# Kernel tuning notes

Hardware: AMD Instinct MI355X
Metric: run time of the kernel (lower is better)

## Reference

```python
"""Hybrid autoregressive decoder trunk of DEPTH layers with parallel head groups (Hymba-style).

Each layer:
  adaLN: (shift, scale, gate) x 2 = silu(c) @ W_ada + b_ada          c: (BATCH, D_MODEL)
  mixer sub-layer: h = RMSNorm(x) * (1 + scale_a) + shift_a
    one combined input projection h @ W_in, columns partitioned into
      GLA group  : q, k, v, output gate, low-rank decay input  (4 heads, dk=64, dv=128)
      MLA group  : q latent, kv latent, shared rotary key        (4 heads, nope=128, rope=64, v=128)
    GLA: gated linear attention with data-dependent diagonal decay, chunked (chunk 64), head RMSNorm + swish gate
    MLA: low-rank q / kv compression with latent RMSNorm, decoupled rotary key shared over heads,
         per-head QK RMSNorm, causal softmax attention swept in 128-query blocks
    concat [GLA heads | MLA heads] -> one output projection; x += gate_a * out
  channel sub-layer: h = RMSNorm(x) * (1 + scale_f) + shift_f; x += gate_f * (relu(h W1)^2 W2)
Inputs: x (BATCH, SEQ, D_MODEL) f32, c (BATCH, D_MODEL) f32, positions (BATCH, SEQ) int32,
        per-layer weights stacked on a leading DEPTH axis.
Output: (BATCH, SEQ, D_MODEL).
"""
import jax, jax.numpy as jnp
from jax import lax

D_MODEL = 1024
BATCH = 4
SEQ = 8192
DEPTH = 2

GLA_HEADS = 4
GLA_DK = 64
GLA_DV = 128
GLA_GATE_RANK = 16
GLA_TAU = 16.0
GLA_CHUNK = 64
MLA_HEADS = 4
MLA_NOPE = 128
MLA_ROPE = 64
MLA_V = 128
MLA_Q_RANK = 256
MLA_KV_RANK = 128
ROPE_THETA = 10000.0
ATTN_BLOCK = 128
D_GLA = GLA_HEADS * GLA_DV
D_MLA = MLA_HEADS * MLA_V
D_MIX = D_GLA + D_MLA
D_FF = 4 * D_MODEL
N_MOD = 6
RMS_EPS = 1e-6
IN_SIZES = (GLA_HEADS * GLA_DK, GLA_HEADS * GLA_DK, D_GLA, D_GLA, GLA_GATE_RANK,
            MLA_Q_RANK, MLA_KV_RANK, MLA_ROPE)
D_IN = sum(IN_SIZES)


def split_cols(t, sizes):
    idx = []
    acc = 0
    for s in sizes[:-1]:
        acc += s
        idx.append(acc)
    return jnp.split(t, idx, axis=-1)


def rms_norm(x, gain=None):
    xf = x.astype(jnp.float32)
    y = xf * lax.rsqrt(jnp.mean(xf * xf, axis=-1, keepdims=True) + RMS_EPS)
    if gain is not None:
        y = y * gain.astype(jnp.float32)
    return y.astype(x.dtype)


def rope_tables(positions):
    inv_freq = ROPE_THETA ** (-jnp.arange(0, MLA_ROPE, 2, dtype=jnp.float32) / MLA_ROPE)
    ang = positions.astype(jnp.float32)[..., None] * inv_freq
    return jnp.cos(ang), jnp.sin(ang)


def apply_rope(t, cos, sin):
    t = t.astype(jnp.float32)
    half = t.shape[-1] // 2
    t1, t2 = t[..., :half], t[..., half:]
    return jnp.concatenate([t1 * cos - t2 * sin, t2 * cos + t1 * sin], axis=-1)


def gla_chunked(q, k, v, log_a):
    """Causal gated linear attention. q, k, log_a: (B, S, H, dk); v: (B, S, H, dv).
    S_t = diag(alpha_t) S_{t-1} + k_t^T v_t ;  o_t = q_t S_t   (evaluated chunkwise)."""
    B, S, H, dk = q.shape
    dv = v.shape[-1]
    C = GLA_CHUNK
    N = S // C

    def to_chunks(t):
        return t.reshape(B, N, C, H, t.shape[-1]).transpose(1, 0, 3, 2, 4)

    causal = jnp.tril(jnp.ones((C, C), dtype=bool))

    def step(state, inp):
        qc, kc, vc, gc = inp
        b = jnp.cumsum(gc, axis=2)
        o_inter = jnp.einsum('bhcd,bhde->bhce', qc * jnp.exp(b), state)
        diff = b[:, :, :, None, :] - b[:, :, None, :, :]
        decay = jnp.exp(jnp.where(causal[:, :, None], diff, -jnp.inf))
        attn = jnp.sum(qc[:, :, :, None, :] * kc[:, :, None, :, :] * decay, axis=-1)
        o_intra = jnp.einsum('bhij,bhje->bhie', attn, vc)
        b_last = b[:, :, -1:, :]
        k_dec = kc * jnp.exp(b_last - b)
        state = jnp.exp(b_last[:, :, 0, :])[..., None] * state + jnp.einsum('bhcd,bhce->bhde', k_dec, vc)
        return state, o_inter + o_intra

    state0 = jnp.zeros((B, H, dk, dv), dtype=jnp.float32)
    _, o = lax.scan(step, state0, (to_chunks(q), to_chunks(k), to_chunks(v), to_chunks(log_a)))
    return o.transpose(1, 0, 3, 2, 4).reshape(B, S, H, dv)


def mla_attention(q_nope, q_pe, k_nope, k_pe, v):
    """Causal softmax attention over 128-query blocks.
    q_nope (B,S,H,NOPE), q_pe (B,S,H,ROPE), k_nope (B,S,H,NOPE), k_pe (B,S,ROPE) shared, v (B,S,H,V)."""
    B, S, H, _ = q_nope.shape
    NB = S // ATTN_BLOCK
    scale = (MLA_NOPE + MLA_ROPE) ** -0.5
    key_idx = jnp.arange(S)

    def blocks(t):
        return t.reshape(B, NB, ATTN_BLOCK, *t.shape[2:]).swapaxes(0, 1)

    def one_block(args):
        qn, qp, blk = args
        s = (jnp.einsum('bqhd,bkhd->bhqk', qn, k_nope).astype(jnp.float32)
             + jnp.einsum('bqhr,bkr->bhqk', qp, k_pe).astype(jnp.float32)) * scale
        q_idx = blk * ATTN_BLOCK + jnp.arange(ATTN_BLOCK)
        mask = key_idx[None, :] <= q_idx[:, None]
        p = jax.nn.softmax(jnp.where(mask, s, -jnp.inf), axis=-1)
        return jnp.einsum('bhqk,bkhe->bqhe', p.astype(v.dtype), v)

    out = lax.map(one_block, (blocks(q_nope), blocks(q_pe), jnp.arange(NB)))
    return out.swapaxes(0, 1).reshape(B, S, H, v.shape[-1])


def hybrid_mixer(h, cos, sin, w_in, w_gate_up, b_gate, gla_out_norm, q_a_norm, w_q_up,
                 kv_a_norm, w_kv_up, q_norm_nope, k_norm_nope, q_norm_rope, k_norm_rope, w_out):
    B, S, _ = h.shape
    proj = h @ w_in
    g_q, g_k, g_v, g_o, g_a, m_q, m_kv, m_kpe = split_cols(proj, IN_SIZES)

    q = g_q.reshape(B, S, GLA_HEADS, GLA_DK).astype(jnp.float32) * (GLA_DK ** -0.5)
    k = g_k.reshape(B, S, GLA_HEADS, GLA_DK).astype(jnp.float32)
    v = g_v.reshape(B, S, GLA_HEADS, GLA_DV).astype(jnp.float32)
    log_a = jax.nn.log_sigmoid((g_a @ w_gate_up + b_gate).astype(jnp.float32)) / GLA_TAU
    log_a = log_a.reshape(B, S, GLA_HEADS, GLA_DK)
    o = gla_chunked(q, k, v, log_a)
    o = rms_norm(o, gla_out_norm) * jax.nn.silu(g_o.reshape(B, S, GLA_HEADS, GLA_DV).astype(jnp.float32))
    gla_out = o.reshape(B, S, D_GLA).astype(h.dtype)

    qh = (rms_norm(m_q, q_a_norm) @ w_q_up).reshape(B, S, MLA_HEADS, MLA_NOPE + MLA_ROPE)
    q_nope, q_pe = qh[..., :MLA_NOPE], qh[..., MLA_NOPE:]
    q_nope = rms_norm(q_nope, q_norm_nope)
    q_pe = apply_rope(rms_norm(q_pe, q_norm_rope), cos[:, :, None, :], sin[:, :, None, :])
    kv = (rms_norm(m_kv, kv_a_norm) @ w_kv_up).reshape(B, S, MLA_HEADS, MLA_NOPE + MLA_V)
    k_nope, mv = kv[..., :MLA_NOPE], kv[..., MLA_NOPE:]
    k_nope = rms_norm(k_nope, k_norm_nope)
    k_pe = apply_rope(rms_norm(m_kpe, k_norm_rope), cos, sin)
    mla_out = mla_attention(q_nope, q_pe, k_nope, k_pe, mv).reshape(B, S, D_MLA)

    mixed = jnp.concatenate([gla_out, mla_out.astype(gla_out.dtype)], axis=-1)
    return mixed @ w_out


def setup_inputs(seed: int = 0) -> dict:
    key = jax.random.key(seed)
    ks = jax.random.split(key, 24)
    f32 = jnp.float32

    def w(k, shape, fan_in):
        return jax.random.normal(k, shape, f32) * (fan_in ** -0.5)

    def gain(k, shape):
        return 1.0 + 0.02 * jax.random.normal(k, shape, f32)

    x = jax.random.normal(ks[0], (BATCH, SEQ, D_MODEL), f32)
    c = jax.random.normal(ks[1], (BATCH, D_MODEL), f32)
    offsets = jax.random.randint(ks[2], (BATCH, 1), 0, 1024, dtype=jnp.int32)
    positions = (offsets + jnp.arange(SEQ, dtype=jnp.int32)[None, :]).astype(jnp.int32)
    return {
        'x': x,
        'c': c,
        'positions': positions,
        'w_ada': w(ks[3], (DEPTH, D_MODEL, N_MOD * D_MODEL), D_MODEL),
        'b_ada': 0.02 * jax.random.normal(ks[4], (DEPTH, N_MOD * D_MODEL), f32),
        'w_in': w(ks[5], (DEPTH, D_MODEL, D_IN), D_MODEL),
        'w_gate_up': w(ks[6], (DEPTH, GLA_GATE_RANK, GLA_HEADS * GLA_DK), GLA_GATE_RANK),
        'b_gate': 0.1 * jax.random.normal(ks[7], (DEPTH, GLA_HEADS * GLA_DK), f32),
        'gla_out_norm': gain(ks[8], (DEPTH, GLA_DV)),
        'q_a_norm': gain(ks[9], (DEPTH, MLA_Q_RANK)),
        'w_q_up': w(ks[10], (DEPTH, MLA_Q_RANK, MLA_HEADS * (MLA_NOPE + MLA_ROPE)), MLA_Q_RANK),
        'kv_a_norm': gain(ks[11], (DEPTH, MLA_KV_RANK)),
        'w_kv_up': w(ks[12], (DEPTH, MLA_KV_RANK, MLA_HEADS * (MLA_NOPE + MLA_V)), MLA_KV_RANK),
        'q_norm_nope': gain(ks[13], (DEPTH, MLA_NOPE)),
        'k_norm_nope': gain(ks[14], (DEPTH, MLA_NOPE)),
        'q_norm_rope': gain(ks[15], (DEPTH, MLA_ROPE)),
        'k_norm_rope': gain(ks[16], (DEPTH, MLA_ROPE)),
        'w_out': w(ks[17], (DEPTH, D_MIX, D_MODEL), D_MIX),
        'w_mlp_up': w(ks[18], (DEPTH, D_MODEL, D_FF), D_MODEL),
        'w_mlp_down': w(ks[19], (DEPTH, D_FF, D_MODEL), D_FF),
    }


def reference(x, c, positions, w_ada, b_ada, w_in, w_gate_up, b_gate, gla_out_norm, q_a_norm,
              w_q_up, kv_a_norm, w_kv_up, q_norm_nope, k_norm_nope, q_norm_rope, k_norm_rope,
              w_out, w_mlp_up, w_mlp_down):
    cos, sin = rope_tables(positions)
    cond = jax.nn.silu(c)
    for l in range(DEPTH):
        mod = (cond @ w_ada[l] + b_ada[l])[:, None, :]
        shift_a, scale_a, gate_a, shift_f, scale_f, gate_f = jnp.split(mod, N_MOD, axis=-1)
        h = rms_norm(x) * (1.0 + scale_a) + shift_a
        mix = hybrid_mixer(h, cos, sin, w_in[l], w_gate_up[l], b_gate[l], gla_out_norm[l],
                           q_a_norm[l], w_q_up[l], kv_a_norm[l], w_kv_up[l], q_norm_nope[l],
                           k_norm_nope[l], q_norm_rope[l], k_norm_rope[l], w_out[l])
        x = x + gate_a * mix
        h = rms_norm(x) * (1.0 + scale_f) + shift_f
        x = x + gate_f * (jnp.square(jax.nn.relu(h @ w_mlp_up[l])) @ w_mlp_down[l])
    return x
```

## Files before the change

### kernel.hip

```cpp
#include <hip/hip_runtime.h>
#include <hip/hip_bf16.h>
#include <hip/hip_cooperative_groups.h>
#include <cstdio>
#include <cstdint>
#include <cmath>
namespace cg = cooperative_groups;
#define LAS __attribute__((address_space(3)))
__device__ __forceinline__ int opaque_tid() { int t = threadIdx.x; asm volatile("" : "+v"(t)); return t; }
__device__ __forceinline__ int opaque_int(int v) { asm volatile("" : "+s"(v)); return v; }
constexpr int GRID = 256;
namespace pg8 {
#define PG8_LAS __attribute__((address_space(3)))
typedef unsigned short bf16_t;
typedef short bf16x8 __attribute__((ext_vector_type(8)));
typedef float f32x4 __attribute__((ext_vector_type(4)));
typedef unsigned u32x4 __attribute__((ext_vector_type(4)));
constexpr int BM = 256, BK = 64, HALF = 128, HTB = HALF * BK * 2  , STAGE_BYTES = 8 * HTB, NXCD = 8, WGM = 8;

__host__ __device__ __forceinline__ int lds_byte(int r, int c) { const int st = (r >> 4) * 2 + (c >> 5), rr = r & 15, cc = c & 31, ob = rr * 64 + cc * 2; return st * 1024 + (ob ^ (((ob >> 9) & 1) << 5)); }
__host__ __device__ __forceinline__ void stage_rc(int b, int& R, int& C) { const int st = b / 1024, sb = b % 1024, swz = sb ^ (((sb >> 9) & 1) << 5); R = (st >> 1) * 16 + swz / 64; C = (st & 1) * 32 + (swz % 64) / 2; }
__host__ __device__ __forceinline__ int perm32(int rho) { const int n = rho >> 4, i = rho & 15; return 8 * (i >> 2) + 4 * n + (i & 3); }

struct Unit { int pm, pn; };
struct Gemm { const bf16_t* A; const bf16_t* Bt; int M, N, K; };
// ... 353 lines not shown
    { auto rr = __builtin_amdgcn_permlane32_swap(__float_as_uint(ps), __float_as_uint(ps), false, false);
      ps = __uint_as_float(rr[0]) + __uint_as_float(rr[1]); }
    l_reg = l_reg * alpha + ps;
#define PK4(P, B_, OUT) do { unsigned a0 = cvtpk(P[B_+0], P[B_+1]), a1 = cvtpk(P[B_+2], P[B_+3]);                          \
        unsigned b0 = cvtpk(P[B_+4], P[B_+5]), b1 = cvtpk(P[B_+6], P[B_+7]);                                             \
        auto r0 = __builtin_amdgcn_permlane32_swap(a0, b0, false, false); auto r1 = __builtin_amdgcn_permlane32_swap(a1, b1, false, false); \
        u32x4 w = {r0[0], r1[0], r0[1], r1[1]}; OUT = *reinterpret_cast<bf16x8*>(&w); } while (0)
    PK4(p0, 0, pa0); PK4(p0, 8, pa1); PK4(p1, 0, pa2); PK4(p1, 8, pa3);
#undef PK4
}
__device__ __forceinline__ void glds16(const void* gsrc, unsigned lds_dst) { unsigned keep;
    asm volatile("s_mov_b32 %0, m0\n\ts_mov_b32 m0, %2\n\ts_nop 0\n\tglobal_load_lds_dwordx4 %1, off\n\ts_mov_b32 m0, %0" : "=&s"(keep) : "v"(gsrc), "s"(lds_dst) : "memory"); }
#define KRD(dst, a, off) asm volatile("ds_read_b128 %0, %1 offset:%2" : "=&v"(dst) : "v"(a), "i"(off) : "memory")
#define KWAIT(n, x, y) asm volatile("s_waitcnt lgkmcnt(" #n ")" : "+v"(x), "+v"(y) :: "memory")
__device__ __forceinline__ void qkt(f32x16& p0, f32x16& p1, unsigned kslot, int r32, int hi, const bf16x8* qr) {
    unsigned ka[4];
#pragma unroll
    for (int dd = 0; dd < 4; ++dd) ka[dd] = kslot + KSWZ(r32, (dd * 16 + hi * 8) * 2);
    bf16x8 a0, a1, b0, b1, c0, c1;
    p0 = f32x16{}; p1 = f32x16{};
#define ISSUE(X, d0) do { KRD(X##0, ka[(d0) & 3], ((d0) >> 2) * 128); KRD(X##1, ka[(d0) & 3], ((d0) >> 2) * 128 + 32 * KPITCH); } while (0)
#define USE(X, d0, n) do { KWAIT(n, X##0, X##1); p0 = __builtin_amdgcn_mfma_f32_32x32x16_bf16(X##0, qr[d0], p0, 0, 0, 0); p1 = __builtin_amdgcn_mfma_f32_32x32x16_bf16(X##1, qr[d0], p1, 0, 0, 0); } while (0)
    ISSUE(a, 0); ISSUE(b, 1); ISSUE(c, 2);
    USE(a, 0, 4); ISSUE(a, 3); USE(b, 1, 4); ISSUE(b, 4); USE(c, 2, 4); ISSUE(c, 5);
    USE(a, 3, 4); ISSUE(a, 6); USE(b, 4, 4); ISSUE(b, 7); USE(c, 5, 4); ISSUE(c, 8);
    USE(a, 6, 4); ISSUE(a, 9); USE(b, 7, 4); ISSUE(b, 10); USE(c, 8, 4); ISSUE(c, 11);
    USE(a, 9, 4); USE(b, 10, 2); USE(c, 11, 0);
#undef ISSUE
#undef USE
}
#undef KRD
#undef KWAIT
__device__ __forceinline__ void pv_tile(f32x16* o, int vb, bf16x8 pa0, bf16x8 pa1, bf16x8 pa2, bf16x8 pa3) {
#define TRRD(dst, off) asm volatile("ds_read_b64_tr_b16 %0, %1 offset:%2" : "=&v"(dst) : "v"(vb), "i"(off) : "memory")
#define RD8(S, d0) do { constexpr int b_ = v_rd_off(d0, 0, 0); TRRD(S##l0, b_); TRRD(S##h0, b_ + 2048); TRRD(S##l1, b_ + 4096); TRRD(S##h1, b_ + 6144); \
        TRRD(S##l2, b_ + 8192); TRRD(S##h2, b_ + 10240); TRRD(S##l3, b_ + 12288); TRRD(S##h3, b_ + 14336); } while (0)
#define MM4(S, d0) do {   \
        o[d0] = __builtin_amdgcn_mfma_f32_32x32x16_bf16(pa0, (bf16x8){S##l0[0], S##l0[1], S##l0[2], S##l0[3], S##h0[0], S##h0[1], S##h0[2], S##h0[3]}, o[d0], 0, 0, 0);   \
        o[d0] = __builtin_amdgcn_mfma_f32_32x32x16_bf16(pa1, (bf16x8){S##l1[0], S##l1[1], S##l1[2], S##l1[3], S##h1[0], S##h1[1], S##h1[2], S##h1[3]}, o[d0], 0, 0, 0);   \
        o[d0] = __builtin_amdgcn_mfma_f32_32x32x16_bf16(pa2, (bf16x8){S##l2[0], S##l2[1], S##l2[2], S##l2[3], S##h2[0], S##h2[1], S##h2[2], S##h2[3]}, o[d0], 0, 0, 0);   \
        o[d0] = __builtin_amdgcn_mfma_f32_32x32x16_bf16(pa3, (bf16x8){S##l3[0], S##l3[1], S##l3[2], S##l3[3], S##h3[0], S##h3[1], S##h3[2], S##h3[3]}, o[d0], 0, 0, 0); } while (0)
    s16x4 Al0, Al1, Al2, Al3, Ah0, Ah1, Ah2, Ah3, Bl0, Bl1, Bl2, Bl3, Bh0, Bh1, Bh2, Bh3;
    RD8(A, 0); RD8(B, 1);
    asm volatile("s_waitcnt lgkmcnt(8)" ::: "memory"); SBAR(); MM4(A, 0); SBAR();
    RD8(A, 2);
    asm volatile("s_waitcnt lgkmcnt(8)" ::: "memory"); SBAR(); MM4(B, 1); SBAR();
    RD8(B, 3);
    asm volatile("s_waitcnt lgkmcnt(8)" ::: "memory"); SBAR(); MM4(A, 2); SBAR();
    asm volatile("s_waitcnt lgkmcnt(0)" ::: "memory"); SBAR(); MM4(B, 3);
#undef MM4
#undef RD8
#undef TRRD
}
struct BlockRef { const bf16* Q; const bf16* K; const bf16* V; bf16* O; int P0; };
#define WAIT_BAR(N) asm volatile("s_waitcnt vmcnt(" #N ") lgkmcnt(0)\n\ts_barrier" ::: "memory")
__device__ __forceinline__ void attn_block(const BlockRef& cur, char* lds) {
    const int tid = opaque_tid(), wid = __builtin_amdgcn_readfirstlane(tid >> 6), lane = tid & 63, r32 = lane & 31, hi = lane >> 5;
    const int NT = cur.P0 / KVBLK + QB / KVBLK;
    const int qlo = cur.P0 + wid * QBLK, qm = qlo + r32 - 4 * hi;
    char* V_lds = lds; char* K_lds = lds + NSLOT * SHM_V;
    float* ws = (float*)(lds + LDS_WS) + wid * 64; float* li_l = ws, * al_l = ws + 32;
    float m_reg = -1e30f, l_reg = 0; f32x16 o[4] = {};
    const unsigned lds0 = (unsigned)(uintptr_t)lds;
    const int vb0 = (int)lds0 + v_rd_base(lane);
    unsigned kgo[3], vgo[2];
#pragma unroll
    for (int i = 0; i < 3; ++i) { const int ob = (wid * 3 + i) * 1024 + lane * 16, row = ob / 384, rem = ob % 384, g = rem >> 7, cp = (rem & 127) >> 4, c = cp ^ KS3(row);
        kgo[i] = (unsigned)(row * 384 + g * 128 + c * 16); }
#pragma unroll
    for (int i = 0; i < 2; ++i) { const int ob = (wid * 2 + i) * 1024 + lane * 16, st = ob >> 9, rem = ob & 511, kk = (st >> 2) * 8 + (rem >> 6), c = (st & 3) * 32 + ((rem & 63) >> 1);
        const int k = (kk & ~0xC) | ((kk & 4) << 1) | ((kk & 8) >> 1);
        vgo[i] = (unsigned)(k * 256 + c * 2); }
    const char* Kg = (const char*)cur.K; const char* Vg = (const char*)cur.V;
#define DMA_TILE(t, slot) do { const char* kt_ = Kg + (size_t)(t) * (KVBLK * DQ * 2); const char* vt_ = Vg + (size_t)(t) * (KVBLK * DV * 2);                       \
        const unsigned kd_ = lds0 + NSLOT * SHM_V + (slot) * SHM_K + wid * 3072, vd_ = lds0 + (slot) * SHM_V + wid * 2048;                                         \
        glds16(kt_ + kgo[0], (unsigned)__builtin_amdgcn_readfirstlane(kd_)); glds16(kt_ + kgo[1], (unsigned)__builtin_amdgcn_readfirstlane(kd_ + 1024));           \
        glds16(kt_ + kgo[2], (unsigned)__builtin_amdgcn_readfirstlane(kd_ + 2048));                                                                                \
        glds16(vt_ + vgo[0], (unsigned)__builtin_amdgcn_readfirstlane(vd_)); glds16(vt_ + vgo[1], (unsigned)__builtin_amdgcn_readfirstlane(vd_ + 1024)); } while (0)
    DMA_TILE(0, 0); DMA_TILE(1, 1);
    bf16x8 qr[12];
#pragma unroll
    for (int d0 = 0; d0 < 12; ++d0) qr[d0] = load8(cur.Q + (size_t)(wid * QBLK + r32) * DQ + d0 * 16 + hi * 8);
    WAIT_BAR(0);
    __builtin_amdgcn_s_waitcnt(0);
#pragma unroll
    for (int d0 = 0; d0 < 12; ++d0) asm volatile("" : "+v"(qr[d0]));
#define RESC(a) do { if (__any((a) < 1.f)) { if (hi == 0) al_l[r32] = (a); asm volatile("s_waitcnt lgkmcnt(0)" ::: "memory");              \
                     for (int d_ = 0; d_ < 4; ++d_) for (int r = 0; r < 16; ++r) o[d_][r] *= al_l[crow(r, hi)]; } } while (0)
#define KBASE(t) ((t) * KVBLK)
#define MASKT(P0_, P1_, t) do { const int kb_ = KBASE(t); if (kb_ + KVBLK - 1 > qlo) mask_tile(P0_, P1_, qm - kb_); } while (0)
    f32x16 p0, p1; float mn, al; bf16x8 pa0, pa1, pa2, pa3;
    int sl = 0, sl2 = 2;
    for (int t = 0; t < NT; ++t) {
        if (t + 2 < NT) DMA_TILE(t + 2, sl2);
        qkt(p0, p1, lds0 + NSLOT * SHM_V + sl * SHM_K, r32, hi, qr); SBAR();
        MASKT(p0, p1, t); partialSM(p0, p1, m_reg, mn, al);
        RESC(al);
        finishSM(p0, p1, al, l_reg, pa0, pa1, pa2, pa3); SBAR();
        pv_tile(o, vb0 + sl * SHM_V, pa0, pa1, pa2, pa3); SBAR();
        if (t + 2 < NT) WAIT_BAR(5); else WAIT_BAR(0);
        sl2 = sl; sl = (sl == NSLOT - 1) ? 0 : sl + 1;
    }
    if (hi == 0) li_l[r32] = l_reg; asm volatile("s_waitcnt lgkmcnt(0)" ::: "memory");
    float rli[16];
#pragma unroll
    for (int r = 0; r < 16; ++r) rli[r] = __builtin_amdgcn_rcpf(li_l[crow(r, hi)]);
    bf16* Ow = cur.O + (size_t)(wid * QBLK) * LDO;
#pragma unroll
    for (int r = 0; r < 16; ++r) { const int orow = crow(r, hi);
#pragma unroll
        for (int d0 = 0; d0 < 4; ++d0) { const float v = o[d0][r] * rli[r];
            const float vn = __shfl_xor(v, 1);
            if ((r32 & 1) == 0) *(unsigned*)(Ow + (size_t)orow * LDO + d0 * 32 + r32) = cvtpk(v, vn); } }
    WAIT_BAR(0);
#undef RESC
#undef KBASE
#undef MASKT
#undef DMA_TILE
}
#undef WAIT_BAR
struct Item { int bh, qb0, qb1; };
__device__ __forceinline__ Item decode(int L) { Item it; const int xcd = L & 7, k = L >> 3; it.bh = (k >> 4) * 8 + xcd; const int x = k & 15; it.qb0 = x; it.qb1 = 31 - x; return it; }
__device__ __forceinline__ BlockRef mkref(const Item& it, int pass, const bf16* Q, const bf16* K, const bf16* V, bf16* mixed) {
    const int qb = pass ? it.qb1 : it.qb0; BlockRef r;
    r.Q = Q + ((size_t)it.bh * SEQL + (size_t)qb * QB) * DQ; r.K = K + (size_t)it.bh * SEQL * DQ; r.V = V + (size_t)it.bh * SEQL * DV;
    r.O = mixed + ((size_t)(it.bh >> 2) * SEQL + (size_t)qb * QB) * LDO + 512 + (it.bh & 3) * 128; r.P0 = qb * QB;
    return r;
}
__device__ __forceinline__ void attn_phase(char* lds, const bf16* Q, const bf16* K, const bf16* V, bf16* mixed) {
    for (int L = blockIdx.x; L < 256; L += GRID) {
        const Item it = decode(L);
        attn_block(mkref(it, 0, Q, K, V, mixed), lds);
        attn_block(mkref(it, 1, Q, K, V, mixed), lds);
    }
}
#undef KSWZ
#undef KS3
#undef SBAR
}
namespace mk {
typedef unsigned short bf16_t;
typedef short bf16x8 __attribute__((ext_vector_type(8)));
typedef float f32x4 __attribute__((ext_vector_type(4)));
typedef float f32x2 __attribute__((ext_vector_type(2)));
typedef float f32x16 __attribute__((ext_vector_type(16)));
typedef unsigned u32x2 __attribute__((ext_vector_type(2)));
typedef unsigned u32x4 __attribute__((ext_vector_type(4)));
constexpr int NB = 4, SEQ = 8192, T = NB * SEQ, DM = 1024, DEPTH = 2, DFF = 4096, NIN = 2048, NMOD = 6 * DM;
constexpr float EPS = 1e-6f;
constexpr size_t MiB = 1u << 20;
constexpr size_t W_IN = 0, W_Q = 4 * MiB, W_KV = W_Q + 384 * 1024, W_O = W_KV + 256 * 1024, W_1 = W_O + 2 * MiB, W_2 = W_1 + 8 * MiB, W_LAYER = 23 * MiB;
static_assert(W_2 + 8 * MiB <= W_LAYER, "weights");
constexpr size_t WS_W = 0, WS_MOD = 46 * MiB, WS_COS = 47 * MiB, WS_SIN = 51 * MiB, WS_HN = 55 * MiB, WS_QN = 119 * MiB, WS_KVN = 135 * MiB,
                 WS_GST = 143 * MiB, WS_GDV = 207 * MiB, WS_R = 208 * MiB, WS_BT = 464 * MiB, WS_RSS = 496 * MiB, WS_BIAS = 497 * MiB, WS_END = 498 * MiB;
constexpr size_t WS_BAR = WS_MOD + 512 * 1024;
constexpr size_t R_PROJ = 0, R_Q = 128 * MiB, R_K = 176 * MiB, R_V = 224 * MiB;
constexpr int MISC_OFF = 157696;
constexpr int LDS_BYTES = MISC_OFF + 64;
constexpr int EPI_OFF = 131072;

__device__ __forceinline__ float bf2f(unsigned short v) { return __uint_as_float((unsigned)v << 16); }
typedef __bf16 hwbf16x2 __attribute__((ext_vector_type(2)));
__device__ __forceinline__ unsigned pk2(float lo, float hi) { const f32x2 v = {lo, hi}; return __builtin_bit_cast(unsigned, __builtin_convertvector(v, hwbf16x2)); }
__device__ __forceinline__ unsigned f2bf(float f) { return pk2(f, 0.f) & 0xffffu; }
__device__ __forceinline__ float wave_sum(float v) {
#pragma unroll
    for (int o = 1; o < 64; o <<= 1) v += __shfl_xor(v, o);
    return v;
}
__device__ __forceinline__ float half_sum32(float v) {
#pragma unroll
    for (int o = 1; o < 32; o <<= 1) v += __shfl_xor(v, o);
    return v;
}
__device__ __forceinline__ int crow(int r, int hi) { return (r & 3) + 8 * (r >> 2) + 4 * hi; }

__device__ __forceinline__ int src_col(int map, int n) {
    if (map == 1) { if (n < 1536) return n; if (n < 1984) return n + 16; if (n < 2000) return n - 1984 + 1536; return -1; }
    if (map == 2) { if (n < 512) return (n >> 7) * 192 + (n & 127); const int c = n - 512, bj = c >> 7, hd = (c & 127) >> 5, w = c & 31; return hd * 192 + 128 + 32 * bj + w; }
    return n;
}
__device__ __forceinline__ void transpose_item(const float* W, int K, int N, int NP, bf16_t* WT, int map, LAS float* scr, int item, int lane) {
    const int nblk = NP / 32, kb = item / nblk, nb = item % nblk, k0 = 64 * kb, n0 = 32 * nb;
    const int sc = src_col(map, n0 + (lane & 31));
    float tv[32];
#pragma unroll
    for (int i = 0; i < 32; ++i) { const int kk = 2 * i + (lane >> 5); tv[i] = sc >= 0 ? W[(size_t)(k0 + kk) * N + sc] : 0.f; }
#pragma unroll
    for (int i = 0; i < 32; ++i) { const int kk = 2 * i + (lane >> 5); scr[kk * 33 + (lane & 31)] = tv[i]; }
    asm volatile("s_waitcnt lgkmcnt(0)" ::: "memory");
    const int c = lane & 7;
#pragma unroll
    for (int j = 0; j < 4; ++j) { const int n = (lane >> 3) + 8 * j; const LAS float* s = scr + (8 * c) * 33 + n;
        u32x4 o; o.x = pk2(s[0 * 33], s[1 * 33]); o.y = pk2(s[2 * 33], s[3 * 33]); o.z = pk2(s[4 * 33], s[5 * 33]); o.w = pk2(s[6 * 33], s[7 * 33]);
        *(u32x4*)(WT + (size_t)(n0 + n) * K + k0 + 8 * c) = o; }
    asm volatile("s_waitcnt lgkmcnt(0)" ::: "memory");
}
__device__ __forceinline__ void adaln_unit(int u, const float* c, const float* w_ada, const float* b_ada, float* mod, LAS float* lds) {
    const int tid = opaque_tid(), wave = tid >> 6, lane = tid & 63;
    const int l = u / 96, n0 = (u % 96) * 64;
    LAS float* sc = lds; LAS float* red = lds + 4096;
    for (int i = tid; i < 4096; i += 512) { const float v = c[i]; sc[i] = v / (1.0f + __expf(-v)); }
    __syncthreads();
    const float* wp = w_ada + (size_t)l * DM * NMOD + n0 + lane;
    float a0 = 0.f, a1 = 0.f, a2 = 0.f, a3 = 0.f;
#pragma unroll 32
    for (int k = wave * 128; k < wave * 128 + 128; ++k) { const float w = wp[(size_t)k * NMOD]; a0 += sc[k] * w; a1 += sc[1024 + k] * w; a2 += sc[2048 + k] * w; a3 += sc[3072 + k] * w; }
    red[(wave * 4 + 0) * 64 + lane] = a0; red[(wave * 4 + 1) * 64 + lane] = a1; red[(wave * 4 + 2) * 64 + lane] = a2; red[(wave * 4 + 3) * 64 + lane] = a3;
    __syncthreads();
    if (tid < 256) { const int b = tid >> 6; float s = b_ada[(size_t)l * NMOD + n0 + lane];
#pragma unroll
        for (int w = 0; w < 8; ++w) s += red[(w * 4 + b) * 64 + lane];
        mod[((size_t)l * 4 + b) * NMOD + n0 + lane] = s; }
    __syncthreads();
}
__device__ __forceinline__ void prenorm_rows(const float* __restrict__ xin, bf16_t* __restrict__ an, float* __restrict__ rss, const float* __restrict__ modl, int coff) {
    const int tid = opaque_tid(), lane = tid & 63, gw = blockIdx.x * 8 + (tid >> 6), NGW = GRID * 8;
#pragma unroll 4
    for (int t = gw; t < T; t += NGW) {
        const f32x4* xr = (const f32x4*)(xin + (size_t)t * DM) + lane; f32x4 v[4]; float ss = 0.f;
#pragma unroll
        for (int j = 0; j < 4; ++j) { v[j] = xr[64 * j]; ss += (v[j][0] * v[j][0] + v[j][1] * v[j][1]) + (v[j][2] * v[j][2] + v[j][3] * v[j][3]); }
        ss = wave_sum(ss); if (lane == 0) rss[t] = ss;
        const float* mb = modl + (size_t)(t >> 13) * NMOD;
#pragma unroll
        for (int j = 0; j < 4; ++j) { const int col = 256 * j + 4 * lane;
            const f32x4 sc = *(const f32x4*)(mb + coff + col);
            const f32x4 h = v[j] * (sc + 1.0f);
            u32x2 w; w.x = pk2(h[0], h[1]); w.y = pk2(h[2], h[3]); *(u32x2*)(an + (size_t)t * DM + col) = w; }
    }
}
__device__ __forceinline__ void bias_rows(const bf16_t* __restrict__ Wt, int N, const float* __restrict__ modl, int soff, float* __restrict__ bias) {
    const int tid = opaque_tid(), lane = tid & 63, gw = blockIdx.x * 8 + (tid >> 6), NGW = GRID * 8;
#pragma unroll 2
    for (int n = gw; n < N; n += NGW) {
        const u32x4 w0 = *(const u32x4*)(Wt + (size_t)n * 1024 + 16 * lane), w1 = *(const u32x4*)(Wt + (size_t)n * 1024 + 16 * lane + 8);
        float wf[16];
#pragma unroll
        for (int e2 = 0; e2 < 4; ++e2) { wf[2 * e2] = __uint_as_float(w0[e2] << 16); wf[2 * e2 + 1] = __uint_as_float(w0[e2] & 0xffff0000u);
                                         wf[8 + 2 * e2] = __uint_as_float(w1[e2] << 16); wf[8 + 2 * e2 + 1] = __uint_as_float(w1[e2] & 0xffff0000u); }
#pragma unroll
        for (int b = 0; b < 4; ++b) { const float* sp = modl + (size_t)b * NMOD + soff + 16 * lane; float s = 0.f;
#pragma unroll
            for (int q = 0; q < 4; ++q) { const f32x4 sv = *(const f32x4*)(sp + 4 * q); s += (sv[0] * wf[4 * q] + sv[1] * wf[4 * q + 1]) + (sv[2] * wf[4 * q + 2] + sv[3] * wf[4 * q + 3]); }
            s = wave_sum(s); if (lane == 0) bias[(size_t)b * N + n] = s; }
    }
}
__device__ __forceinline__ void prep_tokens(const bf16_t* __restrict__ proj, bf16_t* __restrict__ qn, bf16_t* __restrict__ kvn, bf16_t* __restrict__ Kb, const float* __restrict__ qa, const float* __restrict__ kva, const float* __restrict__ kr,
                                            const float* __restrict__ cosT, const float* __restrict__ sinT) {
    const int tid = opaque_tid(), lane = tid & 63, gw = blockIdx.x * 8 + (tid >> 6), NGW = GRID * 8;
#pragma unroll 4
    for (int t = gw; t < T; t += NGW) {
        const bf16_t* pr = proj + (size_t)t * NIN;
        { const u32x2 w = *(const u32x2*)(pr + 1536 + 4 * lane);
          const float q0 = __uint_as_float(w.x << 16), q1 = __uint_as_float(w.x & 0xffff0000u), q2 = __uint_as_float(w.y << 16), q3 = __uint_as_float(w.y & 0xffff0000u);
          const float rr = 1.0f / sqrtf(wave_sum((q0 * q0 + q1 * q1) + (q2 * q2 + q3 * q3)) * (1.0f / 256.0f) + EPS);
          const f32x4 g = *(const f32x4*)(qa + 4 * lane);
          u32x2 o; o.x = pk2(q0 * rr * g[0], q1 * rr * g[1]); o.y = pk2(q2 * rr * g[2], q3 * rr * g[3]); *(u32x2*)(qn + (size_t)t * 256 + 4 * lane) = o; }
        { const unsigned w = *(const unsigned*)(pr + 1792 + 2 * lane);
          const float k0 = __uint_as_float(w << 16), k1 = __uint_as_float(w & 0xffff0000u);
          const float rr = 1.0f / sqrtf(wave_sum(k0 * k0 + k1 * k1) * (1.0f / 128.0f) + EPS);
          const f32x2 g = *(const f32x2*)(kva + 2 * lane);
          *(unsigned*)(kvn + (size_t)t * 128 + 2 * lane) = pk2(k0 * rr * g[0], k1 * rr * g[1]); }
        { float y = bf2f(pr[1920 + lane]);
          const float rr = 1.0f / sqrtf(wave_sum(y * y) * (1.0f / 64.0f) + EPS);
          y = y * rr * kr[lane];
          const float pn = __shfl_xor(y, 32); const int j = lane & 31;
          const float c = cosT[(size_t)t * 32 + j], s = sinT[(size_t)t * 32 + j];
          const float o = lane < 32 ? y * c - pn * s : y * c + pn * s;
          const bf16_t ob = (bf16_t)f2bf(o); const int b = t >> 13, sp = t & 8191;
#pragma unroll
          for (int h = 0; h < 4; ++h) Kb[((size_t)(b * 4 + h) * SEQ + sp) * 192 + 128 + lane] = ob; }
    }
}
__device__ __forceinline__ void gla_pass_a(LAS unsigned char* ldsl, const bf16_t* __restrict__ proj, const float* __restrict__ wgu, const float* __restrict__ bg, float* __restrict__ Btab, float* __restrict__ Gst, float* __restrict__ Gdv) {
    const int tid = opaque_tid(), lane = tid & 63, r = lane & 31, hh = lane >> 5, wv = tid >> 6, gw = blockIdx.x * 8 + wv, NGW = GRID * 8;
    LAS float* Bw = (LAS float*)(ldsl + wv * 16384);
    LAS unsigned char* Tl = ldsl + wv * 16384 + 8192;
    LAS bf16_t* Th = (LAS bf16_t*)Tl;
    for (int u = gw; u < 16 * 128 * 2; u += NGW) { const int item = u >> 1, dkb = u & 1;
        const int bh = item >> 7, n = item & 127, b = bh >> 2, h = bh & 3; const size_t row0 = (size_t)b * SEQ + (size_t)n * 64;
        const int dk = 32 * dkb + r;
        { const bf16_t* kp = proj + (row0 + (lane >> 3)) * NIN + 256 + h * 64 + (lane & 7) * 8; u32x4 sv[8];
#pragma unroll
          for (int i = 0; i < 8; ++i) sv[i] = *(const u32x4*)(kp + (size_t)(8 * i) * NIN);
#pragma unroll
          for (int i = 0; i < 8; ++i) *(LAS u32x4*)(Tl + (8 * i + (lane >> 3)) * 128 + (lane & 7) * 16) = sv[i]; }
        float bl;
        { float w[16];
#pragma unroll
          for (int q = 0; q < 16; ++q) w[q] = wgu[q * 256 + h * 64 + dk];
          const float bias = bg[h * 64 + dk];
          float loc[32]; float a = 0.f;
#pragma unroll
          for (int t0 = 0; t0 < 32; t0 += 8) { u32x4 g0[8], g1[8];
#pragma unroll
              for (int i = 0; i < 8; ++i) { const bf16_t* ga = proj + (row0 + 32 * hh + t0 + i) * NIN + 1984; g0[i] = *(const u32x4*)ga; g1[i] = *(const u32x4*)(ga + 8); }
#pragma unroll
              for (int i = 0; i < 8; ++i) { float x = bias;
#pragma unroll
                  for (int e2 = 0; e2 < 4; ++e2) { x += __uint_as_float(g0[i][e2] << 16) * w[2 * e2] + __uint_as_float(g0[i][e2] & 0xffff0000u) * w[2 * e2 + 1];
                                                   x += __uint_as_float(g1[i][e2] << 16) * w[8 + 2 * e2] + __uint_as_float(g1[i][e2] & 0xffff0000u) * w[8 + 2 * e2 + 1]; }
                  a += (fminf(x, 0.f) - __logf(1.0f + __expf(-fabsf(x)))) * (1.0f / 16.0f);
                  loc[t0 + i] = a; } }
          const float tot0 = __shfl(a, r);
          const float off = hh ? tot0 : 0.f;
#pragma unroll
          for (int t = 0; t < 32; ++t) { const float v = loc[t] + off; Bw[(32 * hh + t) * 32 + r] = v; Btab[(row0 + 32 * hh + t) * 256 + h * 64 + dk] = v; }
          bl = Bw[63 * 32 + r]; }
        bf16x8 bv[4];
#pragma unroll
        for (int ks = 0; ks < 4; ++ks) { u32x4 w;
#pragma unroll
            for (int j2 = 0; j2 < 4; ++j2) { const int t = 16 * ks + 8 * hh + 2 * j2;
                w[j2] = pk2(bf2f(Th[t * 64 + dk]) * __expf(bl - Bw[t * 32 + r]), bf2f(Th[(t + 1) * 64 + dk]) * __expf(bl - Bw[(t + 1) * 32 + r])); }
            bv[ks] = __builtin_bit_cast(bf16x8, w); }
        f32x16 acc[4] = {};
#pragma unroll
        for (int half = 0; half < 2; ++half) {
            { const bf16_t* vp = proj + (row0 + 32 * half + (lane >> 4)) * NIN + 512 + h * 128 + (lane & 15) * 8; u32x4 sv[8];
#pragma unroll
              for (int i = 0; i < 8; ++i) sv[i] = *(const u32x4*)(vp + (size_t)(4 * i) * NIN);
#pragma unroll
              for (int i = 0; i < 8; ++i) *(LAS u32x4*)(Tl + (4 * i + (lane >> 4)) * 256 + (lane & 15) * 16) = sv[i]; }
#pragma unroll
// ... 335 lines not shown
```

Measured before the change: 2.957 ms.

## Software-pipeline MLA attention softmax with QK/PV and vectorize prep kernels

The MLA attention loop is restructured into ping-pong half-steps. Each step's QK^T MFMAs are interleaved with the previous tile's exp/pack/rowsum, and the PV MFMAs with the next tile's max reduction and exponent scaling. K and V DMA are split so K tiles are prefetched further ahead. Separately, prep_tokens processes four tokens per wave with 16-lane vectorized loads and shuffles, the adaLN matvec uses f32x4 weight loads with shuffle reductions, and the weight transpose loads f32x4. The pipelining raises register pressure and adds complex barrier ordering that could hurt occupancy or correctness.

```diff
diff --git a/kernel.hip b/kernel.hip
--- a/kernel.hip
+++ b/kernel.hip
@@ -429,6 +429,86 @@
 #undef RD8
 #undef TRRD
 }
+#define KRD(dst, a, off) asm volatile("ds_read_b128 %0, %1 offset:%2" : "=&v"(dst) : "v"(a), "i"(off) : "memory")
+#define KWAIT(n, x, y) asm volatile("s_waitcnt lgkmcnt(" #n ")" : "+v"(x), "+v"(y) :: "memory")
+#define PK4(P, B_, OUT) do { unsigned a0_ = cvtpk(P[B_+0], P[B_+1]), a1_ = cvtpk(P[B_+2], P[B_+3]);                          \
+        unsigned b0_ = cvtpk(P[B_+4], P[B_+5]), b1_ = cvtpk(P[B_+6], P[B_+7]);                                             \
+        auto r0_ = __builtin_amdgcn_permlane32_swap(a0_, b0_, false, false); auto r1_ = __builtin_amdgcn_permlane32_swap(a1_, b1_, false, false); \
+        u32x4 w_ = {r0_[0], r1_[0], r0_[1], r1_[1]}; OUT = *reinterpret_cast<bf16x8*>(&w_); } while (0)
+__device__ __forceinline__ void qkt_fin(f32x16& x0, f32x16& x1, unsigned kslot, int r32, int hi, const bf16x8* qr,
+                                        f32x16& y0, f32x16& y1, float alpha, float& l_reg, bf16x8& pa0, bf16x8& pa1, bf16x8& pa2, bf16x8& pa3) {
+    unsigned ka[4];
+#pragma unroll
+    for (int dd = 0; dd < 4; ++dd) ka[dd] = kslot + KSWZ(r32, (dd * 16 + hi * 8) * 2);
+    bf16x8 a0, a1, b0, b1, c0, c1;
+    x0 = f32x16{}; x1 = f32x16{};
+    float sacc = 0.f;
+#define ISSUE(X, d0) do { KRD(X##0, ka[(d0) & 3], ((d0) >> 2) * 128); KRD(X##1, ka[(d0) & 3], ((d0) >> 2) * 128 + 32 * KPITCH); } while (0)
+#define USE(X, d0, n) do { KWAIT(n, X##0, X##1); x0 = __builtin_amdgcn_mfma_f32_32x32x16_bf16(X##0, qr[d0], x0, 0, 0, 0); x1 = __builtin_amdgcn_mfma_f32_32x32x16_bf16(X##1, qr[d0], x1, 0, 0, 0); } while (0)
+#define GAP_E(g) do { y1[2 * (g)] = __builtin_amdgcn_exp2f(y1[2 * (g)]); y1[2 * (g) + 1] = __builtin_amdgcn_exp2f(y1[2 * (g) + 1]); sacc += y0[2 * (g)]; sacc += y0[2 * (g) + 1]; SBAR(); } while (0)
+    ISSUE(a, 0); ISSUE(b, 1); ISSUE(c, 2); SBAR();
+    USE(a, 0, 4); ISSUE(a, 3); GAP_E(0); USE(b, 1, 4); ISSUE(b, 4); GAP_E(1); USE(c, 2, 4); ISSUE(c, 5); GAP_E(2);
+    USE(a, 3, 4); ISSUE(a, 6); GAP_E(3); USE(b, 4, 4); ISSUE(b, 7); GAP_E(4); USE(c, 5, 4); ISSUE(c, 8); GAP_E(5);
+    USE(a, 6, 4); ISSUE(a, 9); GAP_E(6); USE(b, 7, 4); ISSUE(b, 10); GAP_E(7);
+    USE(c, 8, 4); ISSUE(c, 11); PK4(y0, 0, pa0); sacc += (y1[0] + y1[1]) + (y1[2] + y1[3]); SBAR();
+    USE(a, 9, 4); PK4(y0, 8, pa1); sacc += (y1[4] + y1[5]) + (y1[6] + y1[7]); SBAR();
+    USE(b, 10, 2); PK4(y1, 0, pa2); sacc += (y1[8] + y1[9]) + (y1[10] + y1[11]); SBAR();
+    USE(c, 11, 0); PK4(y1, 8, pa3); sacc += (y1[12] + y1[13]) + (y1[14] + y1[15]);
+    { auto rr = __builtin_amdgcn_permlane32_swap(__float_as_uint(sacc), __float_as_uint(sacc), false, false);
+      sacc = __uint_as_float(rr[0]) + __uint_as_float(rr[1]); }
+    l_reg = l_reg * alpha + sacc;
+#undef ISSUE
+#undef USE
+#undef GAP_E
+}
+__device__ __forceinline__ void pv_part(f32x16* o, int vb, bf16x8 pa0, bf16x8 pa1, bf16x8 pa2, bf16x8 pa3, f32x16& x0, f32x16& x1, float& m_reg, float& mn, float& alpha) {
+#define TRRD(dst, off) asm volatile("ds_read_b64_tr_b16 %0, %1 offset:%2" : "=&v"(dst) : "v"(vb), "i"(off) : "memory")
+#define RD8(S, d0) do { constexpr int b_ = v_rd_off(d0, 0, 0); TRRD(S##l0, b_); TRRD(S##h0, b_ + 2048); TRRD(S##l1, b_ + 4096); TRRD(S##h1, b_ + 6144); \
+        TRRD(S##l2, b_ + 8192); TRRD(S##h2, b_ + 10240); TRRD(S##l3, b_ + 12288); TRRD(S##h3, b_ + 14336); } while (0)
+#define MM4(S, d0) do {   \
+        o[d0] = __builtin_amdgcn_mfma_f32_32x32x16_bf16(pa0, (bf16x8){S##l0[0], S##l0[1], S##l0[2], S##l0[3], S##h0[0], S##h0[1], S##h0[2], S##h0[3]}, o[d0], 0, 0, 0);   \
+        o[d0] = __builtin_amdgcn_mfma_f32_32x32x16_bf16(pa1, (bf16x8){S##l1[0], S##l1[1], S##l1[2], S##l1[3], S##h1[0], S##h1[1], S##h1[2], S##h1[3]}, o[d0], 0, 0, 0);   \
+        o[d0] = __builtin_amdgcn_mfma_f32_32x32x16_bf16(pa2, (bf16x8){S##l2[0], S##l2[1], S##l2[2], S##l2[3], S##h2[0], S##h2[1], S##h2[2], S##h2[3]}, o[d0], 0, 0, 0);   \
+        o[d0] = __builtin_amdgcn_mfma_f32_32x32x16_bf16(pa3, (bf16x8){S##l3[0], S##l3[1], S##l3[2], S##l3[3], S##h3[0], S##h3[1], S##h3[2], S##h3[3]}, o[d0], 0, 0, 0); } while (0)
+#define MX3(a, b, c) __builtin_fmaxf(__builtin_fmaxf((a), (b)), (c))
+    s16x4 Al0, Al1, Al2, Al3, Ah0, Ah1, Ah2, Ah3, Bl0, Bl1, Bl2, Bl3, Bh0, Bh1, Bh2, Bh3;
+    constexpr float C2 = 1.4426950408889634f * SCALE;
+    RD8(A, 0); RD8(B, 1);
+    asm volatile("s_waitcnt lgkmcnt(8)" ::: "memory"); SBAR(); MM4(A, 0);
+    float ma = MX3(x0[0], x0[1], x1[0]), mb = MX3(x0[2], x0[3], x1[1]); ma = MX3(ma, x1[2], x1[3]);
+    ma = MX3(ma, x0[4], x0[5]); mb = MX3(mb, x0[6], x0[7]); ma = MX3(ma, x1[4], x1[5]); mb = MX3(mb, x1[6], x1[7]);
+    SBAR();
+    RD8(A, 2);
+    asm volatile("s_waitcnt lgkmcnt(8)" ::: "memory"); SBAR(); MM4(B, 1);
+    ma = MX3(ma, x0[8], x0[9]); mb = MX3(mb, x0[10], x0[11]); ma = MX3(ma, x1[8], x1[9]); mb = MX3(mb, x1[10], x1[11]);
+    ma = MX3(ma, x0[12], x0[13]); mb = MX3(mb, x0[14], x0[15]); ma = MX3(ma, x1[12], x1[13]); mb = MX3(mb, x1[14], x1[15]);
+    float pmax = __builtin_fmaxf(ma, mb);
+    { auto rr = __builtin_amdgcn_permlane32_swap(__float_as_uint(pmax), __float_as_uint(pmax), false, false);
+      pmax = fmaxf(__uint_as_float(rr[0]), __uint_as_float(rr[1])); }
+    if (__builtin_expect(__all((pmax - m_reg) * SCALE <= THR), 1)) { mn = m_reg; alpha = 1.f; }
+    else { mn = fmaxf(m_reg, pmax); alpha = __builtin_amdgcn_exp2f((m_reg - mn) * C2); m_reg = mn; }
+    const float mnL = -mn * C2;
+    SBAR();
+    RD8(B, 3);
+    asm volatile("s_waitcnt lgkmcnt(8)" ::: "memory"); SBAR(); MM4(A, 2);
+#pragma unroll
+    for (int r = 0; r < 16; ++r) x0[r] = fmaf(x0[r], C2, mnL);
+#pragma unroll
+    for (int r = 0; r < 16; ++r) x1[r] = fmaf(x1[r], C2, mnL);
+#pragma unroll
+    for (int r = 0; r < 6; ++r) x0[r] = __builtin_amdgcn_exp2f(x0[r]);
+    SBAR();
+    asm volatile("s_waitcnt lgkmcnt(0)" ::: "memory"); SBAR(); MM4(B, 3);
+#pragma unroll
+    for (int r = 6; r < 16; ++r) x0[r] = __builtin_amdgcn_exp2f(x0[r]);
+#undef MX3
+#undef MM4
+#undef RD8
+#undef TRRD
+}
+#undef KRD
+#undef KWAIT
+#undef PK4
 struct BlockRef { const bf16* Q; const bf16* K; const bf16* V; bf16* O; int P0; };
 #define WAIT_BAR(N) asm volatile("s_waitcnt vmcnt(" #N ") lgkmcnt(0)\n\ts_barrier" ::: "memory")
 __device__ __forceinline__ void attn_block(const BlockRef& cur, char* lds) {
@@ -449,12 +529,12 @@
         const int k = (kk & ~0xC) | ((kk & 4) << 1) | ((kk & 8) >> 1);
         vgo[i] = (unsigned)(k * 256 + c * 2); }
     const char* Kg = (const char*)cur.K; const char* Vg = (const char*)cur.V;
-#define DMA_TILE(t, slot) do { const char* kt_ = Kg + (size_t)(t) * (KVBLK * DQ * 2); const char* vt_ = Vg + (size_t)(t) * (KVBLK * DV * 2);                       \
-        const unsigned kd_ = lds0 + NSLOT * SHM_V + (slot) * SHM_K + wid * 3072, vd_ = lds0 + (slot) * SHM_V + wid * 2048;                                         \
+#define DMA_K(t, slot) do { const char* kt_ = Kg + (size_t)(t) * (KVBLK * DQ * 2); const unsigned kd_ = lds0 + NSLOT * SHM_V + (slot) * SHM_K + wid * 3072;                \
         glds16(kt_ + kgo[0], (unsigned)__builtin_amdgcn_readfirstlane(kd_)); glds16(kt_ + kgo[1], (unsigned)__builtin_amdgcn_readfirstlane(kd_ + 1024));           \
-        glds16(kt_ + kgo[2], (unsigned)__builtin_amdgcn_readfirstlane(kd_ + 2048));                                                                                \
+        glds16(kt_ + kgo[2], (unsigned)__builtin_amdgcn_readfirstlane(kd_ + 2048)); } while (0)
+#define DMA_V(t, slot) do { const char* vt_ = Vg + (size_t)(t) * (KVBLK * DV * 2); const unsigned vd_ = lds0 + (slot) * SHM_V + wid * 2048;                                  \
         glds16(vt_ + vgo[0], (unsigned)__builtin_amdgcn_readfirstlane(vd_)); glds16(vt_ + vgo[1], (unsigned)__builtin_amdgcn_readfirstlane(vd_ + 1024)); } while (0)
-    DMA_TILE(0, 0); DMA_TILE(1, 1);
+    DMA_K(0, 0); DMA_V(0, 0); DMA_K(1, 1); DMA_K(2, 2); DMA_V(1, 1);
     bf16x8 qr[12];
 #pragma unroll
     for (int d0 = 0; d0 < 12; ++d0) qr[d0] = load8(cur.Q + (size_t)(wid * QBLK + r32) * DQ + d0 * 16 + hi * 8);
@@ -466,18 +546,26 @@
                      for (int d_ = 0; d_ < 4; ++d_) for (int r = 0; r < 16; ++r) o[d_][r] *= al_l[crow(r, hi)]; } } while (0)
 #define KBASE(t) ((t) * KVBLK)
 #define MASKT(P0_, P1_, t) do { const int kb_ = KBASE(t); if (kb_ + KVBLK - 1 > qlo) mask_tile(P0_, P1_, qm - kb_); } while (0)
-    f32x16 p0, p1; float mn, al; bf16x8 pa0, pa1, pa2, pa3;
-    int sl = 0, sl2 = 2;
-    for (int t = 0; t < NT; ++t) {
-        if (t + 2 < NT) DMA_TILE(t + 2, sl2);
-        qkt(p0, p1, lds0 + NSLOT * SHM_V + sl * SHM_K, r32, hi, qr); SBAR();
-        MASKT(p0, p1, t); partialSM(p0, p1, m_reg, mn, al);
-        RESC(al);
-        finishSM(p0, p1, al, l_reg, pa0, pa1, pa2, pa3); SBAR();
-        pv_tile(o, vb0 + sl * SHM_V, pa0, pa1, pa2, pa3); SBAR();
-        if (t + 2 < NT) WAIT_BAR(5); else WAIT_BAR(0);
-        sl2 = sl; sl = (sl == NSLOT - 1) ? 0 : sl + 1;
-    }
+    f32x16 pA0, pA1, pB0, pB1; float mnA, mnB, alA, alB; bf16x8 pa0, pa1, pa2, pa3;
+    int ks0 = 0, ks1 = 1, ks2 = 2;
+    qkt(pA0, pA1, lds0 + NSLOT * SHM_V, r32, hi, qr); SBAR();
+    MASKT(pA0, pA1, 0); partialSM(pA0, pA1, m_reg, mnA, alA);
+    asm volatile("s_waitcnt lgkmcnt(0)\n\ts_barrier" ::: "memory");
+#define HALF_STEP(PX0, PX1, mnX, alX, PY0, PY1, alY, t) do {                                                                   \
+        if ((t) + 2 < NT) DMA_K((t) + 2, ks0); if ((t) + 1 < NT) DMA_V((t) + 1, ks2);                                         \
+        SBAR(); qkt_fin(PX0, PX1, lds0 + NSLOT * SHM_V + ks1 * SHM_K, r32, hi, qr, PY0, PY1, alY, l_reg, pa0, pa1, pa2, pa3); SBAR(); \
+        MASKT(PX0, PX1, (t));                                                                                                 \
+        pv_part(o, vb0 + ks0 * SHM_V, pa0, pa1, pa2, pa3, PX0, PX1, m_reg, mnX, alX);                                         \
+        if ((t) + 2 < NT) WAIT_BAR(5); else WAIT_BAR(0);                                                                      \
+        RESC(alX); { const int k_ = ks0; ks0 = ks1; ks1 = ks2; ks2 = k_; } } while (0)
+    for (int t = 1; t + 1 < NT; t += 2) {
+        HALF_STEP(pB0, pB1, mnB, alB, pA0, pA1, alA, t);
+        HALF_STEP(pA0, pA1, mnA, alA, pB0, pB1, alB, t + 1);
+    }
+    HALF_STEP(pB0, pB1, mnB, alB, pA0, pA1, alA, NT - 1);
+    finishSM(pB0, pB1, alB, l_reg, pa0, pa1, pa2, pa3); SBAR();
+    pv_tile(o, vb0 + ks0 * SHM_V, pa0, pa1, pa2, pa3); SBAR();
+#undef HALF_STEP
     if (hi == 0) li_l[r32] = l_reg; asm volatile("s_waitcnt lgkmcnt(0)" ::: "memory");
     float rli[16];
 #pragma unroll
@@ -493,7 +581,8 @@
 #undef RESC
 #undef KBASE
 #undef MASKT
-#undef DMA_TILE
+#undef DMA_K
+#undef DMA_V
 }
 #undef WAIT_BAR
 struct Item { int bh, qb0, qb1; };
@@ -559,12 +648,13 @@
 }
 __device__ __forceinline__ void transpose_item(const float* W, int K, int N, int NP, bf16_t* WT, int map, LAS float* scr, int item, int lane) {
     const int nblk = NP / 32, kb = item / nblk, nb = item % nblk, k0 = 64 * kb, n0 = 32 * nb;
-    const int sc = src_col(map, n0 + (lane & 31));
-    float tv[32];
-#pragma unroll
-    for (int i = 0; i < 32; ++i) { const int kk = 2 * i + (lane >> 5); tv[i] = sc >= 0 ? W[(size_t)(k0 + kk) * N + sc] : 0.f; }
-#pragma unroll
-    for (int i = 0; i < 32; ++i) { const int kk = 2 * i + (lane >> 5); scr[kk * 33 + (lane & 31)] = tv[i]; }
+    const int n4 = (lane & 7) * 4, kr = lane >> 3;
+    const int sc = src_col(map, n0 + n4);
+    f32x4 tv[8];
+#pragma unroll
+    for (int i = 0; i < 8; ++i) tv[i] = sc >= 0 ? *(const f32x4*)(W + (size_t)(k0 + 8 * i + kr) * N + sc) : (f32x4){0.f, 0.f, 0.f, 0.f};
+#pragma unroll
+    for (int i = 0; i < 8; ++i) { LAS float* d = scr + (8 * i + kr) * 33 + n4; d[0] = tv[i][0]; d[1] = tv[i][1]; d[2] = tv[i][2]; d[3] = tv[i][3]; }
     asm volatile("s_waitcnt lgkmcnt(0)" ::: "memory");
     const int c = lane & 7;
 #pragma unroll
@@ -579,11 +669,18 @@
     LAS float* sc = lds; LAS float* red = lds + 4096;
     for (int i = tid; i < 4096; i += 512) { const float v = c[i]; sc[i] = v / (1.0f + __expf(-v)); }
     __syncthreads();
-    const float* wp = w_ada + (size_t)l * DM * NMOD + n0 + lane;
-    float a0 = 0.f, a1 = 0.f, a2 = 0.f, a3 = 0.f;
-#pragma unroll 32
-    for (int k = wave * 128; k < wave * 128 + 128; ++k) { const float w = wp[(size_t)k * NMOD]; a0 += sc[k] * w; a1 += sc[1024 + k] * w; a2 += sc[2048 + k] * w; a3 += sc[3072 + k] * w; }
-    red[(wave * 4 + 0) * 64 + lane] = a0; red[(wave * 4 + 1) * 64 + lane] = a1; red[(wave * 4 + 2) * 64 + lane] = a2; red[(wave * 4 + 3) * 64 + lane] = a3;
+    const int n4 = (lane & 15) * 4, kq = lane >> 4;
+    const float* wp = w_ada + (size_t)l * DM * NMOD + n0 + n4;
+    f32x4 a0 = {0.f, 0.f, 0.f, 0.f}, a1 = a0, a2 = a0, a3 = a0;
+#pragma unroll 16
+    for (int i = 0; i < 32; ++i) { const int k = wave * 128 + 4 * i + kq; const f32x4 w = *(const f32x4*)(wp + (size_t)k * NMOD);
+        a0 += w * sc[k]; a1 += w * sc[1024 + k]; a2 += w * sc[2048 + k]; a3 += w * sc[3072 + k]; }
+#pragma unroll
+    for (int e2 = 0; e2 < 4; ++e2) { a0[e2] += __shfl_xor(a0[e2], 16); a0[e2] += __shfl_xor(a0[e2], 32); a1[e2] += __shfl_xor(a1[e2], 16); a1[e2] += __shfl_xor(a1[e2], 32);
+                                     a2[e2] += __shfl_xor(a2[e2], 16); a2[e2] += __shfl_xor(a2[e2], 32); a3[e2] += __shfl_xor(a3[e2], 16); a3[e2] += __shfl_xor(a3[e2], 32); }
+    if (kq == 0) {
+#pragma unroll
+        for (int e2 = 0; e2 < 4; ++e2) { red[(wave * 4 + 0) * 64 + n4 + e2] = a0[e2]; red[(wave * 4 + 1) * 64 + n4 + e2] = a1[e2]; red[(wave * 4 + 2) * 64 + n4 + e2] = a2[e2]; red[(wave * 4 + 3) * 64 + n4 + e2] = a3[e2]; } }
     __syncthreads();
     if (tid < 256) { const int b = tid >> 6; float s = b_ada[(size_t)l * NMOD + n0 + lane];
 #pragma unroll
@@ -623,31 +720,54 @@
             s = wave_sum(s); if (lane == 0) bias[(size_t)b * N + n] = s; }
     }
 }
+__device__ __forceinline__ float sum16(float v) { v += __shfl_xor(v, 1); v += __shfl_xor(v, 2); v += __shfl_xor(v, 4); v += __shfl_xor(v, 8); return v; }
 __device__ __forceinline__ void prep_tokens(const bf16_t* __restrict__ proj, bf16_t* __restrict__ qn, bf16_t* __restrict__ kvn, bf16_t* __restrict__ Kb, const float* __restrict__ qa, const float* __restrict__ kva, const float* __restrict__ kr,
                                             const float* __restrict__ cosT, const float* __restrict__ sinT) {
-    const int tid = opaque_tid(), lane = tid & 63, gw = blockIdx.x * 8 + (tid >> 6), NGW = GRID * 8;
-#pragma unroll 4
-    for (int t = gw; t < T; t += NGW) {
+    const int tid = opaque_tid(), lane = tid & 63, sub = lane >> 4, l16 = lane & 15, gw = blockIdx.x * 8 + (tid >> 6), NGW = GRID * 8;
+    f32x4 gq[4], gkv[2];
+#pragma unroll
+    for (int i = 0; i < 4; ++i) gq[i] = *(const f32x4*)(qa + 16 * l16 + 4 * i);
+#pragma unroll
+    for (int i = 0; i < 2; ++i) gkv[i] = *(const f32x4*)(kva + 8 * l16 + 4 * i);
+    const f32x4 gr = *(const f32x4*)(kr + 4 * l16);
+#pragma unroll 2
+    for (int tg = gw; tg < T / 4; tg += NGW) { const int t = 4 * tg + sub;
         const bf16_t* pr = proj + (size_t)t * NIN;
-        { const u32x2 w = *(const u32x2*)(pr + 1536 + 4 * lane);
-          const float q0 = __uint_as_float(w.x << 16), q1 = __uint_as_float(w.x & 0xffff0000u), q2 = __uint_as_float(w.y << 16), q3 = __uint_as_float(w.y & 0xffff0000u);
-          const float rr = 1.0f / sqrtf(wave_sum((q0 * q0 + q1 * q1) + (q2 * q2 + q3 * q3)) * (1.0f / 256.0f) + EPS);
-          const f32x4 g = *(const f32x4*)(qa + 4 * lane);
-          u32x2 o; o.x = pk2(q0 * rr * g[0], q1 * rr * g[1]); o.y = pk2(q2 * rr * g[2], q3 * rr * g[3]); *(u32x2*)(qn + (size_t)t * 256 + 4 * lane) = o; }
-        { const unsigned w = *(const unsigned*)(pr + 1792 + 2 * lane);
-          const float k0 = __uint_as_float(w << 16), k1 = __uint_as_float(w & 0xffff0000u);
-          const float rr = 1.0f / sqrtf(wave_sum(k0 * k0 + k1 * k1) * (1.0f / 128.0f) + EPS);
-          const f32x2 g = *(const f32x2*)(kva + 2 * lane);
-          *(unsigned*)(kvn + (size_t)t * 128 + 2 * lane) = pk2(k0 * rr * g[0], k1 * rr * g[1]); }
-        { float y = bf2f(pr[1920 + lane]);
-          const float rr = 1.0f / sqrtf(wave_sum(y * y) * (1.0f / 64.0f) + EPS);
-          y = y * rr * kr[lane];
-          const float pn = __shfl_xor(y, 32); const int j = lane & 31;
-          const float c = cosT[(size_t)t * 32 + j], s = sinT[(size_t)t * 32 + j];
-          const float o = lane < 32 ? y * c - pn * s : y * c + pn * s;
-          const bf16_t ob = (bf16_t)f2bf(o); const int b = t >> 13, sp = t & 8191;
-#pragma unroll
-          for (int h = 0; h < 4; ++h) Kb[((size_t)(b * 4 + h) * SEQ + sp) * 192 + 128 + lane] = ob; }
+        const u32x4 q0 = *(const u32x4*)(pr + 1536 + 16 * l16), q1 = *(const u32x4*)(pr + 1536 + 16 * l16 + 8);
+        const u32x4 k0 = *(const u32x4*)(pr + 1792 + 8 * l16);
+        const u32x2 p0 = *(const u32x2*)(pr + 1920 + 4 * l16);
+        const f32x4 c4 = *(const f32x4*)(cosT + (size_t)t * 32 + 4 * (l16 & 7)), s4 = *(const f32x4*)(sinT + (size_t)t * 32 + 4 * (l16 & 7));
+        { float f[16]; float ss = 0.f;
+#pragma unroll
+          for (int e2 = 0; e2 < 4; ++e2) { f[2 * e2] = __uint_as_float(q0[e2] << 16); f[2 * e2 + 1] = __uint_as_float(q0[e2] & 0xffff0000u); f[8 + 2 * e2] = __uint_as_float(q1[e2] << 16); f[8 + 2 * e2 + 1] = __uint_as_float(q1[e2] & 0xffff0000u); }
+#pragma unroll
+          for (int e2 = 0; e2 < 16; ++e2) ss += f[e2] * f[e2];
+          const float rr = __builtin_amdgcn_rsqf(sum16(ss) * (1.0f / 256.0f) + EPS);
+          u32x4 o0, o1;
+#pragma unroll
+          for (int e2 = 0; e2 < 4; ++e2) { o0[e2] = pk2(f[2 * e2] * rr * gq[e2 >> 1][2 * (e2 & 1)], f[2 * e2 + 1] * rr * gq[e2 >> 1][2 * (e2 & 1) + 1]);
+                                           o1[e2] = pk2(f[8 + 2 * e2] * rr * gq[2 + (e2 >> 1)][2 * (e2 & 1)], f[8 + 2 * e2 + 1] * rr * gq[2 + (e2 >> 1)][2 * (e2 & 1) + 1]); }
+          *(u32x4*)(qn + (size_t)t * 256 + 16 * l16) = o0; *(u32x4*)(qn + (size_t)t * 256 + 16 * l16 + 8) = o1; }
+        { float f[8]; float ss = 0.f;
+#pragma unroll
+          for (int e2 = 0; e2 < 4; ++e2) { f[2 * e2] = __uint_as_float(k0[e2] << 16); f[2 * e2 + 1] = __uint_as_float(k0[e2] & 0xffff0000u); }
+#pragma unroll
+          for (int e2 = 0; e2 < 8; ++e2) ss += f[e2] * f[e2];
+          const float rr = __builtin_amdgcn_rsqf(sum16(ss) * (1.0f / 128.0f) + EPS);
+          u32x4 o0;
+#pragma unroll
+          for (int e2 = 0; e2 < 4; ++e2) o0[e2] = pk2(f[2 * e2] * rr * gkv[e2 >> 1][2 * (e2 & 1)], f[2 * e2 + 1] * rr * gkv[e2 >> 1][2 * (e2 & 1) + 1]);
+          *(u32x4*)(kvn + (size_t)t * 128 + 8 * l16) = o0; }
+        { float y[4] = {__uint_as_float(p0[0] << 16), __uint_as_float(p0[0] & 0xffff0000u), __uint_as_float(p0[1] << 16), __uint_as_float(p0[1] & 0xffff0000u)};
+          const float rr = __builtin_amdgcn_rsqf(sum16((y[0] * y[0] + y[1] * y[1]) + (y[2] * y[2] + y[3] * y[3])) * (1.0f / 64.0f) + EPS);
+          float ov[4];
+#pragma unroll
+          for (int i = 0; i < 4; ++i) { y[i] = y[i] * rr * gr[i]; const float pn = __shfl_xor(y[i], 8);
+              ov[i] = l16 < 8 ? y[i] * c4[i] - pn * s4[i] : y[i] * c4[i] + pn * s4[i]; }
+          u32x2 w; w.x = pk2(ov[0], ov[1]); w.y = pk2(ov[2], ov[3]);
+          const int b = t >> 13, sp = t & 8191;
+#pragma unroll
+          for (int h = 0; h < 4; ++h) *(u32x2*)(Kb + ((size_t)(b * 4 + h) * SEQ + sp) * 192 + 128 + 4 * l16) = w; }
     }
 }
 __device__ __forceinline__ void gla_pass_a(LAS unsigned char* ldsl, const bf16_t* __restrict__ proj, const float* __restrict__ wgu, const float* __restrict__ bg, float* __restrict__ Btab, float* __restrict__ Gst, float* __restrict__ Gdv) {
```

New measurement: 2.863 ms (median of 2 runs). -3.2%, faster.
